# Kernel tuning notes

Measured on AMD Instinct MI355X. Metric: run time of the kernel, lower is better.

## Reference

```python
"""Hybrid parallel-head-group decoder layer (Hymba-style integration).

One trunk layer: adaLN-modulated RMSNorm -> ONE combined input projection whose
columns are partitioned into (a) sliding-window GQA with learned attention sinks
(gpt-oss style, window 128, banded 128-query blocks, NoPE) plus its SiLU gate path,
and (b) an S5 diagonal complex state-space branch (groups of 16 channels, each group
sharing one 64-dim complex diagonal state, ZOH discretisation, associative scan)
with D skip, GELU + half-GLU, plus its SiLU gate path. Branch outputs are RMS-normed,
gated, concatenated over head groups, sent through ONE output projection and added
to the residual through the adaLN gate. Final RMSNorm.

Inputs: x (BATCH, SEQ, D_MODEL) float32, c (BATCH, D_MODEL) float32, parameters.
Output: (BATCH, SEQ, D_MODEL).
"""
import math
import jax, jax.numpy as jnp
from jax import lax

D_MODEL = 2048
BATCH = 2
SEQ = 16384
DEPTH = 1

HEAD_DIM = 64
N_Q_HEADS = (3 * D_MODEL // 4) // HEAD_DIM
N_KV_HEADS = max(1, N_Q_HEADS // 8)
Q_PER_KV = N_Q_HEADS // N_KV_HEADS
ATTN_WIDTH = N_Q_HEADS * HEAD_DIM
KV_WIDTH = N_KV_HEADS * HEAD_DIM
WINDOW = 128
BLOCK = 128
SSM_GROUP = 16
SSM_WIDTH = D_MODEL - ATTN_WIDTH
N_SSM_GROUPS = SSM_WIDTH // SSM_GROUP
STATE = 64
SSM_CHUNK = 128
DT_MIN = 1e-3
DT_MAX = 1e-1
MIX_WIDTH = ATTN_WIDTH + SSM_WIDTH
IN_WIDTH = 2 * ATTN_WIDTH + 2 * KV_WIDTH + 2 * SSM_WIDTH
SPLITS = (ATTN_WIDTH,
          ATTN_WIDTH + KV_WIDTH,
          ATTN_WIDTH + 2 * KV_WIDTH,
          2 * ATTN_WIDTH + 2 * KV_WIDTH,
          2 * ATTN_WIDTH + 2 * KV_WIDTH + SSM_WIDTH)
EPS = 1e-5


def rms_norm(x, gain):
    xf = x.astype(jnp.float32)
    var = jnp.mean(xf * xf, axis=-1, keepdims=True)
    return (xf * lax.rsqrt(var + EPS) * gain.astype(jnp.float32)).astype(x.dtype)


def sliding_window_attention(q, k, v, sinks):
    b, s, _ = q.shape
    nb = s // BLOCK
    q = q.reshape(b, nb, BLOCK, N_KV_HEADS, Q_PER_KV, HEAD_DIM) * (HEAD_DIM ** -0.5)
    k = k.reshape(b, nb, BLOCK, N_KV_HEADS, HEAD_DIM)
    v = v.reshape(b, nb, BLOCK, N_KV_HEADS, HEAD_DIM)
    pad = ((0, 0), (1, 0), (0, 0), (0, 0), (0, 0))
    k_band = jnp.concatenate([jnp.pad(k[:, :-1], pad), k], axis=2)
    v_band = jnp.concatenate([jnp.pad(v[:, :-1], pad), v], axis=2)
    qi = jnp.arange(BLOCK)[:, None]
    kj = jnp.arange(2 * BLOCK)[None, :]
    rel = kj - BLOCK - qi
    band = (rel <= 0) & (rel > -WINDOW)
    sink_logits = sinks.astype(jnp.float32).reshape(N_KV_HEADS, Q_PER_KV)

    def block_fn(args):
        qb, kb, vb, blk = args
        mask = band & ((blk > 0) | (kj >= BLOCK))
        scores = jnp.einsum('bqhgd,bkhd->bhgqk', qb.astype(jnp.float32), kb.astype(jnp.float32))
        scores = jnp.where(mask, scores, -jnp.inf)
        sink = jnp.broadcast_to(sink_logits[None, :, :, None, None], scores.shape[:-1] + (1,))
        probs = jax.nn.softmax(jnp.concatenate([scores, sink], axis=-1), axis=-1)[..., :-1]
        return jnp.einsum('bhgqk,bkhd->bqhgd', probs.astype(vb.dtype), vb)

    out = lax.map(block_fn, (jnp.moveaxis(q, 1, 0), jnp.moveaxis(k_band, 1, 0),
                             jnp.moveaxis(v_band, 1, 0), jnp.arange(nb)))
    return jnp.moveaxis(out, 0, 1).reshape(b, s, ATTN_WIDTH)


def _complex_affine_combine(e1, e2):
    a1r, a1i, b1r, b1i = e1
    a2r, a2i, b2r, b2i = e2
    return (a2r * a1r - a2i * a1i,
            a2r * a1i + a2i * a1r,
            a2r * b1r - a2i * b1i + b2r,
            a2r * b1i + a2i * b1r + b2i)


def s5_ssm(u, lam_re, lam_im, log_step, b_re, b_im, c_re, c_im, d_skip):
    f32 = jnp.float32
    bsz, s, _ = u.shape
    uf = u.astype(f32).reshape(bsz, s, N_SSM_GROUPS, SSM_GROUP)
    lr, li = lam_re.astype(f32), lam_im.astype(f32)
    step = jnp.exp(log_step.astype(f32))[:, None]
    decay = jnp.exp(lr * step)
    abar_re, abar_im = decay * jnp.cos(li * step), decay * jnp.sin(li * step)
    den = lr * lr + li * li
    nr, ni = abar_re - 1.0, abar_im
    coef_re = (nr * lr + ni * li) / den
    coef_im = (ni * lr - nr * li) / den
    br, bi = b_re.astype(f32), b_im.astype(f32)
    bbar_re = coef_re[..., None] * br - coef_im[..., None] * bi
    bbar_im = coef_re[..., None] * bi + coef_im[..., None] * br
    cr, ci = c_re.astype(f32), c_im.astype(f32)
    nc = s // SSM_CHUNK
    u_chunks = jnp.moveaxis(uf.reshape(bsz, nc, SSM_CHUNK, N_SSM_GROUPS, SSM_GROUP), 1, 0)
    a_re = jnp.broadcast_to(abar_re, (bsz, SSM_CHUNK, N_SSM_GROUPS, STATE))
    a_im = jnp.broadcast_to(abar_im, (bsz, SSM_CHUNK, N_SSM_GROUPS, STATE))

    def chunk_fn(carry, uc):
        h0r, h0i = carry
        bu_re = jnp.einsum('btgc,gpc->btgp', uc, bbar_re)
        bu_im = jnp.einsum('btgc,gpc->btgp', uc, bbar_im)
        acc_r, acc_i, hr, hi = lax.associative_scan(
            _complex_affine_combine, (a_re, a_im, bu_re, bu_im), axis=1)
        hr, hi = (hr + acc_r * h0r[:, None] - acc_i * h0i[:, None],
                  hi + acc_r * h0i[:, None] + acc_i * h0r[:, None])
        y = jnp.einsum('btgp,gcp->btgc', hr, cr) - jnp.einsum('btgp,gcp->btgc', hi, ci)
        return (hr[:, -1], hi[:, -1]), y

    init = (jnp.zeros((bsz, N_SSM_GROUPS, STATE), f32), jnp.zeros((bsz, N_SSM_GROUPS, STATE), f32))
    _, y = lax.scan(chunk_fn, init, u_chunks)
    y = jnp.moveaxis(y, 0, 1).reshape(bsz, s, N_SSM_GROUPS, SSM_GROUP)
    y = y + d_skip.astype(f32).reshape(N_SSM_GROUPS, SSM_GROUP) * uf
    return y.reshape(bsz, s, SSM_WIDTH).astype(u.dtype)


def hybrid_layer(x, c, w_ada, b_ada, norm_gain, w_in, b_in, attn_sinks, attn_out_gain,
                 lam_re, lam_im, log_step, b_re, b_im, c_re, c_im, d_skip,
                 glu_w, glu_b, ssm_out_gain, w_out):
    mod = jax.nn.silu(c.astype(jnp.float32)) @ w_ada.astype(jnp.float32) + b_ada.astype(jnp.float32)
    shift, scale, gate = jnp.split(mod, 3, axis=-1)
    h = (rms_norm(x, norm_gain) * (1.0 + scale[:, None]) + shift[:, None]).astype(x.dtype)
    proj = h @ w_in + b_in
    q, k, v, z_attn, u_ssm, z_ssm = jnp.split(proj, SPLITS, axis=-1)
    attn = sliding_window_attention(q, k, v, attn_sinks)
    attn = rms_norm(attn, attn_out_gain) * jax.nn.silu(z_attn)
    ssm = jax.nn.gelu(s5_ssm(u_ssm, lam_re, lam_im, log_step, b_re, b_im, c_re, c_im, d_skip), approximate=False)
    ssm = ssm * jax.nn.sigmoid(ssm @ glu_w + glu_b)
    ssm = rms_norm(ssm, ssm_out_gain) * jax.nn.silu(z_ssm)
    mixed = jnp.concatenate([attn, ssm], axis=-1)
    out = mixed @ w_out
    return (x + gate[:, None].astype(x.dtype) * out).astype(x.dtype)


def setup_inputs(seed: int = 0) -> dict:
    key = jax.random.key(seed)
    ks = jax.random.split(key, 24)
    f32 = jnp.float32
    L, D, G, P = DEPTH, D_MODEL, N_SSM_GROUPS, STATE
    nrm = lambda k, shp, s: jax.random.normal(k, shp, f32) * s
    lam_im = jnp.broadcast_to(math.pi * jnp.arange(P, dtype=f32), (L, G, P))
    return {
        'x': nrm(ks[0], (BATCH, SEQ, D), 1.0),
        'c': nrm(ks[1], (BATCH, D), 1.0),
        'w_ada': nrm(ks[2], (L, D, 3 * D), 0.5 * D ** -0.5),
        'b_ada': nrm(ks[3], (L, 3 * D), 0.01),
        'norm_gain': 1.0 + nrm(ks[4], (L, D), 0.01),
        'w_in': nrm(ks[5], (L, D, IN_WIDTH), D ** -0.5),
        'b_in': nrm(ks[6], (L, IN_WIDTH), 0.01),
        'attn_sinks': nrm(ks[7], (L, N_Q_HEADS), 1.0),
        'attn_out_gain': 1.0 + nrm(ks[8], (L, ATTN_WIDTH), 0.01),
        'ssm_lambda_re': -0.5 + nrm(ks[9], (L, G, P), 0.01),
        'ssm_lambda_im': lam_im + 0.0 * nrm(ks[10], (L, G, P), 1.0) if False else lam_im + nrm(ks[10], (L, G, P), 0.01),
        'ssm_log_step': jax.random.uniform(ks[11], (L, G), f32, math.log(DT_MIN), math.log(DT_MAX)),
        'ssm_b_re': nrm(ks[12], (L, G, P, SSM_GROUP), (2 * SSM_GROUP) ** -0.5),
        'ssm_b_im': nrm(ks[13], (L, G, P, SSM_GROUP), (2 * SSM_GROUP) ** -0.5),
        'ssm_c_re': nrm(ks[14], (L, G, SSM_GROUP, P), P ** -0.5),
        'ssm_c_im': nrm(ks[15], (L, G, SSM_GROUP, P), P ** -0.5),
        'ssm_d': nrm(ks[16], (L, SSM_WIDTH), 1.0),
        'glu_w': nrm(ks[17], (L, SSM_WIDTH, SSM_WIDTH), SSM_WIDTH ** -0.5),
        'glu_b': nrm(ks[18], (L, SSM_WIDTH), 0.01),
        'ssm_out_gain': 1.0 + nrm(ks[19], (L, SSM_WIDTH), 0.01),
        'w_out': nrm(ks[20], (L, MIX_WIDTH, D), MIX_WIDTH ** -0.5),
        'final_gain': 1.0 + nrm(ks[21], (D,), 0.01),
    }


def reference(x, c, w_ada, b_ada, norm_gain, w_in, b_in, attn_sinks, attn_out_gain,
              ssm_lambda_re, ssm_lambda_im, ssm_log_step, ssm_b_re, ssm_b_im,
              ssm_c_re, ssm_c_im, ssm_d, glu_w, glu_b, ssm_out_gain, w_out, final_gain):
    h = x
    for l in range(DEPTH):
        h = hybrid_layer(h, c, w_ada[l], b_ada[l], norm_gain[l], w_in[l], b_in[l],
                         attn_sinks[l], attn_out_gain[l],
                         ssm_lambda_re[l], ssm_lambda_im[l], ssm_log_step[l],
                         ssm_b_re[l], ssm_b_im[l], ssm_c_re[l], ssm_c_im[l], ssm_d[l],
                         glu_w[l], glu_b[l], ssm_out_gain[l], w_out[l])
    return rms_norm(h, final_gain)
```

## Files before the change

kernel.hip:

```cpp
#include <hip/hip_runtime.h>
#include <hip/hip_cooperative_groups.h>
#include <cstdio>
#include <cstdint>
namespace cg = cooperative_groups;
#define MK_ONE_LAUNCH 1
namespace pg8 {
#define PG8_LAS __attribute__((address_space(3)))
typedef unsigned short bf16_t;
typedef short bf16x8 __attribute__((ext_vector_type(8)));
typedef float f32x4 __attribute__((ext_vector_type(4)));
typedef unsigned u32x4 __attribute__((ext_vector_type(4)));
constexpr int BM = 256, BK = 64, HALF = 128, HTB = HALF * BK * 2  , STAGE_BYTES = 8 * HTB, NXCD = 8, WGM = 8;

__host__ __device__ __forceinline__ int lds_byte(int r, int c) { const int st = (r >> 4) * 2 + (c >> 5), rr = r & 15, cc = c & 31, ob = rr * 64 + cc * 2; return st * 1024 + (ob ^ (((ob >> 9) & 1) << 5)); }
__host__ __device__ __forceinline__ void stage_rc(int b, int& R, int& C) { const int st = b / 1024, sb = b % 1024, swz = sb ^ (((sb >> 9) & 1) << 5); R = (st >> 1) * 16 + swz / 64; C = (st & 1) * 32 + (swz % 64) / 2; }
__host__ __device__ __forceinline__ int perm32(int rho) { const int n = rho >> 4, i = rho & 15; return 8 * (i >> 2) + 4 * n + (i & 3); }

struct Unit { int pm, pn; };
struct Gemm { const bf16_t* A; const bf16_t* Bt; int M, N, K; };

struct StaticOrder {
    int nM, nN, nwg, G, c;
    __host__ __device__ void init(int M, int N, int G_, int c_) { nM = M / BM; nN = N / BM; nwg = nM * nN; G = G_; c = c_; }
    __host__ __device__ bool next(int i, Unit& u) const {
// ... 465 lines not shown
            for (int i = 0; i < 8; ++i) ss[q] += (v[q][i][0] * v[q][i][0] + v[q][i][1] * v[q][i][1]) + (v[q][i][2] * v[q][i][2] + v[q][i][3] * v[q][i][3]);
#pragma unroll
        for (int q = 0; q < 2; ++q) {
            const float rstd = 1.0f / sqrtf(wave_sum(ss[q]) * (1.0f / DM) + EPSN);
            u32x2* o = (u32x2*)(hb + (size_t)(r + q) * DM) + lane;
#pragma unroll
            for (int i = 0; i < 8; ++i) { const f32x4 g4 = *(const LAS f32x4*)(gs + 4 * (lane + 64 * i)), s4 = *(const LAS f32x4*)(sh + 4 * (lane + 64 * i));
                const f32x4 h = v[q][i] * rstd * g4 + s4; u32x2 w; w.x = pkbf(h[0], h[1]); w.y = pkbf(h[2], h[3]); o[64 * i] = w; }
        }
    }
}

#define MFMA32(A, B, C) __builtin_amdgcn_mfma_f32_32x32x16_bf16(A, B, C, 0, 0, 0)
#define MFMA16(A, B, C) __builtin_amdgcn_mfma_f32_16x16x32_bf16(A, B, C, 0, 0, 0)
__device__ __forceinline__ void attn_unit(const Args& a, LAS unsigned char* lds, int b, int kvh, int qb, int tid, int wid, int lane) {
    const bf16_t* proj = (const bf16_t*)(a.ws + WS_PROJ); bf16_t* mixed = (bf16_t*)(a.ws + WS_HB); float* ssqa = (float*)(a.ws + WS_SSQA);
    const int r32 = lane & 31, hi = lane >> 5;
    LAS bf16_t* KS = (LAS bf16_t*)lds;
    LAS bf16_t* VT = (LAS bf16_t*)(lds + 36864);
    LAS bf16_t* OST = (LAS bf16_t*)(lds + 70656 + wid * 4608);
    LAS float* SSQ = (LAS float*)(lds + 107520);
    const long tok0 = (long)b * SEQ + qb * 128;
#pragma unroll
    for (int i = 0; i < 4; ++i) { const int id = tid + 512 * i, row = id >> 3, ch = id & 7;
        u32x4 v = (u32x4){0u, 0u, 0u, 0u};
        if (qb > 0 || row >= 128) v = *(const u32x4*)(proj + (size_t)(tok0 - 128 + row) * NP + COL_K + kvh * 64 + ch * 8);
        *(LAS u32x4*)(KS + row * 72 + ch * 8) = v; }
#pragma unroll
    for (int i = 0; i < 4; ++i) { const int id = tid + 512 * i, row = id & 255, ch = id >> 8;
        u32x4 v = (u32x4){0u, 0u, 0u, 0u};
        if (qb > 0 || row >= 128) v = *(const u32x4*)(proj + (size_t)(tok0 - 128 + row) * NP + COL_V + kvh * 64 + ch * 8);
#pragma unroll
        for (int e = 0; e < 8; ++e) VT[(ch * 8 + e) * 264 + row] = (bf16_t)((v[e >> 1] >> (16 * (e & 1))) & 0xffffu); }
    const int head = kvh * 8 + wid;
    bf16x8 qn[4];
#pragma unroll
    for (int ds = 0; ds < 4; ++ds) qn[ds] = *(const bf16x8*)(proj + (size_t)(tok0 + r32) * NP + COL_Q + head * 64 + 16 * ds + 8 * hi);
    __syncthreads();
    const float sink2 = a.in[7][head] * LOG2E;
    const int oc = (lane & 7) * 8;
    const f32x4 g0 = *(const f32x4*)(a.in[8] + head * 64 + oc), g1 = *(const f32x4*)(a.in[8] + head * 64 + oc + 4);
    const float NEG = -1.0e30f;
    for (int s = 0; s < 4; ++s) {
        bf16x8 qf[4];
#pragma unroll
        for (int ds = 0; ds < 4; ++ds) qf[ds] = qn[ds];
        if (s < 3) { const size_t qtok = (size_t)(tok0 + 32 * (s + 1) + r32);
#pragma unroll
            for (int ds = 0; ds < 4; ++ds) qn[ds] = *(const bf16x8*)(proj + qtok * NP + COL_Q + head * 64 + 16 * ds + 8 * hi); }
        u32x4 zp[4];
#pragma unroll
        for (int i = 0; i < 4; ++i) zp[i] = *(const u32x4*)(proj + (size_t)(tok0 + 32 * s + 8 * i + (lane >> 3)) * NP + COL_ZA + head * 64 + oc);
        f32x16 S[5];
#pragma unroll
        for (int j = 0; j < 5; ++j) { const int kb0 = 32 * (s + j); f32x16 acc = {};
#pragma unroll
            for (int ds = 0; ds < 4; ++ds) { const bf16x8 kf = *(const LAS bf16x8*)(KS + (kb0 + r32) * 72 + 16 * ds + 8 * hi); acc = MFMA32(kf, qf[ds], acc); }
            S[j] = acc; }
#pragma unroll
        for (int r = 0; r < 16; ++r) { const int kk = (r & 3) + 8 * (r >> 2) + 4 * hi; if (kk <= r32) S[0][r] = NEG; if (kk > r32) S[4][r] = NEG; }
        if (qb == 0) {
#pragma unroll
            for (int j = 0; j < 4; ++j) if (s + j < 4) {
#pragma unroll
                for (int r = 0; r < 16; ++r) S[j][r] = NEG; } }
        float m = NEG;
#pragma unroll
        for (int j = 0; j < 5; ++j)
#pragma unroll
            for (int r = 0; r < 16; ++r) m = fmaxf(m, S[j][r]);
        m = fmaxf(m, __shfl_xor(m, 32));
        float l = 0.f;
#pragma unroll
        for (int j = 0; j < 5; ++j)
#pragma unroll
            for (int r = 0; r < 16; ++r) { const float p = __builtin_amdgcn_exp2f(S[j][r] - m); S[j][r] = p; l += p; }
        l += __shfl_xor(l, 32); l += __builtin_amdgcn_exp2f(sink2 - m);
        f32x16 O[2]; O[0] = (f32x16){}; O[1] = (f32x16){};
#pragma unroll
        for (int j = 0; j < 5; ++j)
#pragma unroll
            for (int s2 = 0; s2 < 2; ++s2) {
                u32x4 pw; pw.x = pkbf(S[j][8 * s2 + 0], S[j][8 * s2 + 1]); pw.y = pkbf(S[j][8 * s2 + 2], S[j][8 * s2 + 3]); pw.z = pkbf(S[j][8 * s2 + 4], S[j][8 * s2 + 5]); pw.w = pkbf(S[j][8 * s2 + 6], S[j][8 * s2 + 7]);
                const bf16x8 pf = __builtin_bit_cast(bf16x8, pw);
                const int kv0 = 32 * (s + j) + 16 * s2 + 4 * hi;
#pragma unroll
                for (int dt = 0; dt < 2; ++dt) { const int d = 32 * dt + r32;
                    const u32x2 lo = *(const LAS u32x2*)(VT + d * 264 + kv0), hh = *(const LAS u32x2*)(VT + d * 264 + kv0 + 8);
                    const u32x4 vw = (u32x4){lo.x, lo.y, hh.x, hh.y};
                    O[dt] = MFMA32(__builtin_bit_cast(bf16x8, vw), pf, O[dt]); }
            }
        const float inv = 1.0f / l; float ss = 0.f;
#pragma unroll
        for (int dt = 0; dt < 2; ++dt)
#pragma unroll
            for (int r = 0; r < 16; ++r) { const float o = O[dt][r] * inv; O[dt][r] = o; ss += o * o; }
        ss += __shfl_xor(ss, 32);
        if (hi == 0) SSQ[wid * 128 + 32 * s + r32] = ss;
#pragma unroll
        for (int dt = 0; dt < 2; ++dt)
#pragma unroll
            for (int rg = 0; rg < 4; ++rg) { u32x2 w; w.x = pkbf(O[dt][4 * rg], O[dt][4 * rg + 1]); w.y = pkbf(O[dt][4 * rg + 2], O[dt][4 * rg + 3]);
                *(LAS u32x2*)(OST + r32 * 72 + 32 * dt + 8 * rg + 4 * hi) = w; }
        LDS_WAIT();
#pragma unroll
        for (int i = 0; i < 4; ++i) { const int row = 8 * i + (lane >> 3); const size_t tok = (size_t)(tok0 + 32 * s + row);
            const u32x4 o8 = *(const LAS u32x4*)(OST + row * 72 + oc);
            const u32x4 z8 = zp[i];
            u32x4 w;
            w.x = pkbf(bflo(o8.x) * g0[0] * bflo(z8.x), bfhi(o8.x) * g0[1] * bfhi(z8.x));
            w.y = pkbf(bflo(o8.y) * g0[2] * bflo(z8.y), bfhi(o8.y) * g0[3] * bfhi(z8.y));
            w.z = pkbf(bflo(o8.z) * g1[0] * bflo(z8.z), bfhi(o8.z) * g1[1] * bfhi(z8.z));
            w.w = pkbf(bflo(o8.w) * g1[2] * bflo(z8.w), bfhi(o8.w) * g1[3] * bfhi(z8.w));
#ifdef DBG_NO_ATTN
            w = (u32x4){0u, 0u, 0u, 0u};
#endif
            *(u32x4*)(mixed + tok * DM + head * 64 + oc) = w; }
        LDS_WAIT();
    }
    __syncthreads();
    if (tid < 128) { float t = 0.f;
#pragma unroll
        for (int w = 0; w < 8; ++w) t += SSQ[w * 128 + tid];
        ssqa[(size_t)kvh * MTOK + tok0 + tid] = t; }
    __syncthreads();
}

__device__ __forceinline__ f32x2 gelu_pk(f32x2 v) {
    const f32x2 av = __builtin_elementwise_abs(v), d = av * 0.2316418882f + 1.0f;
    f32x2 t; t.x = __builtin_amdgcn_rcpf(d.x); t.y = __builtin_amdgcn_rcpf(d.y);
    f32x2 q = t * 0.5307027145f + (-0.7265760135f); q = q * t + 0.7107068705f; q = q * t + (-0.142248368f); q = q * t + 0.127414796f; q = q * t;
    const f32x2 s = (v * v) * (-0.72134752044f);
    f32x2 e; e.x = __builtin_amdgcn_exp2f(s.x); e.y = __builtin_amdgcn_exp2f(s.y);
    const f32x2 mm = v * (q * e), r = v - mm;
    f32x2 o; o.x = v.x < 0.f ? mm.x : r.x; o.y = v.y < 0.f ? mm.y : r.y; return o;
}
template <bool FINAL>
__device__ __forceinline__ void ssm_unit(const Args& a, LAS unsigned char* lds, int b, int c64, int tid, int wid, int lane, int next_u = -1) {
    const bf16_t* proj = (const bf16_t*)(a.ws + WS_PROJ); bf16_t* mixed = (bf16_t*)(a.ws + WS_HB);
    const float* abar = (const float*)(a.ws + WS_ABAR); const bf16_t* Bcat = (const bf16_t*)(a.ws + WS_BCAT); const bf16_t* Ccat = (const bf16_t*)(a.ws + WS_CCAT);
    f32x2* Sc = (f32x2*)(a.ws + WS_SC); const f32x2* Hc = (const f32x2*)(a.ws + WS_HC);
    LAS bf16_t* BUF = (LAS bf16_t*)(lds + wid * 8704);
    LAS bf16_t* TILE = (LAS bf16_t*)(lds + 69632);
    LAS float* SSQ2 = (LAS float*)(lds + 136192);
    const size_t tok0 = (size_t)b * SEQ + 64 * c64;
    const int r32 = lane & 31, hi = lane >> 5, r16 = lane & 15, q4 = lane >> 4;
#if defined(PROBE_P5) && PROBE_P5 == 2
    for (int rp_ = 0; rp_ < (FINAL ? 2 : 1); ++rp_) {
    if (rp_) __syncthreads();
#else
    {
#endif
    if (!FINAL) {
#pragma unroll
    for (int i = 0; i < 8; ++i) { const int id = tid + 512 * i, row = id >> 6, ch = id & 63;
        *(LAS u32x4*)(TILE + row * 520 + ch * 8) = *(const u32x4*)(proj + (tok0 + row) * NP + COL_U + ch * 8); }
    }
    bf16x8 bcN[4], ccN[4]; f32x2 abN, h0N = {0.f, 0.f}; f32x4 d4N = {0.f, 0.f, 0.f, 0.f};
#define SSM_LOADC(G_) do { const int g_ = (G_); \
        _Pragma("unroll") for (int jt = 0; jt < 4; ++jt) bcN[jt] = *(const bf16x8*)(Bcat + ((size_t)(g_ * 128 + 32 * jt + r32) * 16 + 8 * hi)); \
        abN = *(const f32x2*)(abar + (size_t)(g_ * 64 + lane) * 2); \
        if (FINAL) { h0N = Hc[((size_t)(b * NCH + c64) * 32 + g_) * 64 + lane]; d4N = *(const f32x4*)(a.in[16] + g_ * 16 + 4 * q4); \
            _Pragma("unroll") for (int ks = 0; ks < 4; ++ks) ccN[ks] = *(const bf16x8*)(Ccat + ((size_t)(g_ * 16 + r16) * 128 + 32 * ks + 8 * q4)); } } while (0)
    SSM_LOADC(wid);
    __syncthreads();
    for (int gi = 0; gi < 4; ++gi) {
        const int g = wid + 8 * gi;
        bf16x8 bc[4], cc[4];
#pragma unroll
        for (int i = 0; i < 4; ++i) { bc[i] = bcN[i]; cc[i] = ccN[i]; }
        const float ar = abN[0], ai = abN[1]; float hr = h0N[0], hq = h0N[1]; const f32x4 d4 = d4N;
        const size_t sidx = ((size_t)(b * NCH + c64) * 32 + g) * 64 + lane;
        if (gi < 3) SSM_LOADC(g + 8);
        for (int hh = 0; hh < 2; ++hh) {
            const bf16x8 uf = *(const LAS bf16x8*)(TILE + (32 * hh + r32) * 520 + g * 16 + 8 * hi);
#pragma unroll
            for (int jt = 0; jt < 4; ++jt) { f32x16 d = {}; d = MFMA32(bc[jt], uf, d);
#pragma unroll
                for (int rg = 0; rg < 4; ++rg) { u32x2 w; w.x = pkbf(d[4 * rg], d[4 * rg + 1]); w.y = pkbf(d[4 * rg + 2], d[4 * rg + 3]);
                    *(LAS u32x2*)(BUF + r32 * 136 + 32 * jt + 8 * rg + 4 * hi) = w; } }
            LDS_WAIT();
#pragma unroll
            for (int t0 = 0; t0 < 32; t0 += 8) { unsigned v[8];
#pragma unroll
                for (int i = 0; i < 8; ++i) v[i] = *(const LAS unsigned*)(BUF + (t0 + i) * 136 + 2 * lane);
#pragma unroll
                for (int i = 0; i < 8; ++i) { const float bur = bflo(v[i]), bui = bfhi(v[i]);
                    const float nr = fmaf(ar, hr, fmaf(-ai, hq, bur)), ni = fmaf(ar, hq, fmaf(ai, hr, bui)); hr = nr; hq = ni;
                    if (FINAL) *(LAS unsigned*)(BUF + (t0 + i) * 136 + 2 * lane) = pkbf(hr, hq); } }
            if (FINAL) {
                LDS_WAIT();
#pragma unroll
                for (int tt = 0; tt < 2; ++tt) { f32x4 y = {};
#pragma unroll
                    for (int ks = 0; ks < 4; ++ks) { const bf16x8 hf = *(const LAS bf16x8*)(BUF + (16 * tt + r16) * 136 + 32 * ks + 8 * q4); y = MFMA16(cc[ks], hf, y); }
                    const int tl = 32 * hh + 16 * tt + r16;
                    const u32x2 u4 = *(const LAS u32x2*)(TILE + tl * 520 + g * 16 + 4 * q4);
                    const f32x2 ga = gelu_pk((f32x2){y[0] + d4[0] * bflo(u4.x), y[1] + d4[1] * bfhi(u4.x)}), gb = gelu_pk((f32x2){y[2] + d4[2] * bflo(u4.y), y[3] + d4[3] * bfhi(u4.y)});
                    u32x2 w; w.x = pkbf(ga.x, ga.y); w.y = pkbf(gb.x, gb.y);
                    *(LAS u32x2*)(TILE + tl * 520 + g * 16 + 4 * q4) = w; }
                LDS_WAIT();
            }
        }
        if (!FINAL) Sc[sidx] = (f32x2){hr, hq};
    }
    }
#undef SSM_LOADC
    if (!FINAL) __syncthreads();
    if (FINAL) {
        const bf16_t* glu = (const bf16_t*)(a.ws + WS_GLU);
        __syncthreads();
#if defined(PROBE_P5) && PROBE_P5 == 3
        for (int i = tid; i < 64 * 65; i += 512) ((LAS u32x4*)lds)[i] = ((const LAS u32x4*)(lds + 69632))[i];
        __syncthreads();
        _Pragma("nounroll") for (int rp3_ = 0; rp3_ < a.ph_hi - 5; ++rp3_) {
        if (rp3_) { for (int i = tid; i < 64 * 65; i += 512) ((LAS u32x4*)(lds + 69632))[i] = ((const LAS u32x4*)lds)[i]; __syncthreads(); }
#else
        {
#endif
        f32x16 acc[2][2];
#pragma unroll
        for (int i = 0; i < 2; ++i)
#pragma unroll
            for (int j = 0; j < 2; ++j) acc[i][j] = (f32x16){};
        const int nb = 64 * wid;
        bf16x8 gA0[4][2], gA1[4][2];
        const bf16_t* gl0 = glu + (size_t)(nb + r32) * SW + 8 * hi;
#define GLU_LOAD(BUFV, c) do { _Pragma("unroll") for (int k4 = 0; k4 < 4; ++k4) { BUFV[k4][0] = *(const bf16x8*)(gl0 + 16 * (4 * (c) + k4)); BUFV[k4][1] = *(const bf16x8*)(gl0 + 32 * SW + 16 * (4 * (c) + k4)); } } while (0)
#define GLU_MMA(BUFV, c) do { _Pragma("unroll") for (int k4 = 0; k4 < 4; ++k4) { const int ks = 4 * (c) + k4; bf16x8 bf[2]; \
            _Pragma("unroll") for (int tt = 0; tt < 2; ++tt) bf[tt] = *(const LAS bf16x8*)(TILE + (32 * tt + r32) * 520 + 16 * ks + 8 * hi); \
            _Pragma("unroll") for (int nt = 0; nt < 2; ++nt) _Pragma("unroll") for (int tt = 0; tt < 2; ++tt) acc[nt][tt] = MFMA32(BUFV[k4][nt], bf[tt], acc[nt][tt]); } } while (0)
#if defined(PROBE_P5) && PROBE_P5 == 1
        for (int rp_ = 0; rp_ < 2; ++rp_) {
        for (int i = 0; i < 2; ++i) for (int j = 0; j < 2; ++j) acc[i][j] = (f32x16){};
#else
        {
#endif
        GLU_LOAD(gA0, 0);
#pragma unroll 1
        for (int c = 0; c < 8; c += 2) {
            GLU_LOAD(gA1, c + 1);
            asm volatile("" ::: "memory");
            GLU_MMA(gA0, c);
            if (c + 2 < 8) GLU_LOAD(gA0, c + 2);
            asm volatile("" ::: "memory");
            GLU_MMA(gA1, c + 1);
        }
        }
#undef GLU_LOAD
#undef GLU_MMA
#pragma unroll
        for (int tt = 0; tt < 2; ++tt) { const int t = 32 * tt + r32; float ss = 0.f;
#pragma unroll
            for (int nt = 0; nt < 2; ++nt)
#pragma unroll
                for (int rg = 0; rg < 4; ++rg) { const int n0 = nb + 32 * nt + 8 * rg + 4 * hi;
                    const u32x2 s4 = *(const LAS u32x2*)(TILE + t * 520 + n0); const f32x4 b4 = *(const f32x4*)(a.in[18] + n0);
                    const float sv[4] = {bflo(s4.x), bfhi(s4.x), bflo(s4.y), bfhi(s4.y)};
#pragma unroll
                    for (int e = 0; e < 4; ++e) { const float gl = acc[nt][tt][4 * rg + e] + b4[e]; const float gv = sv[e] * __builtin_amdgcn_rcpf(1.0f + __builtin_amdgcn_exp2f(-LOG2E * gl));
                        acc[nt][tt][4 * rg + e] = gv; ss += gv * gv; } }
            ss += __shfl_xor(ss, 32);
            if (hi == 0) SSQ2[wid * 64 + t] = ss; }
        u32x4 zpre[8];
#pragma unroll
        for (int i = 0; i < 8; ++i) { const int id = tid + 512 * i, row = id >> 6, ch = id & 63; zpre[i] = *(const u32x4*)(proj + (tok0 + row) * NP + COL_ZS + ch * 8); }
        __syncthreads();
#pragma unroll
        for (int tt = 0; tt < 2; ++tt) { const int t = 32 * tt + r32; float tot = 0.f;
#pragma unroll
            for (int w = 0; w < 8; ++w) tot += SSQ2[w * 64 + t];
            const float* sq = (const float*)(a.ws + WS_SSQA) + tok0 + t;
            const float rstd = sqrtf((((sq[0] + sq[MTOK]) + sq[2 * MTOK]) * (1.0f / AW) + EPSN) / (tot * (1.0f / SW) + EPSN));
#pragma unroll
            for (int nt = 0; nt < 2; ++nt)
#pragma unroll
                for (int rg = 0; rg < 4; ++rg) { const int n0 = nb + 32 * nt + 8 * rg + 4 * hi; const f32x4 g4 = *(const f32x4*)(a.in[19] + n0);
                    u32x2 w; w.x = pkbf(acc[nt][tt][4 * rg] * rstd * g4[0], acc[nt][tt][4 * rg + 1] * rstd * g4[1]); w.y = pkbf(acc[nt][tt][4 * rg + 2] * rstd * g4[2], acc[nt][tt][4 * rg + 3] * rstd * g4[3]);
                    *(LAS u32x2*)(TILE + t * 520 + n0) = w; } }
        __syncthreads();
#pragma unroll
        for (int i = 0; i < 8; ++i) { const int id = tid + 512 * i, row = id >> 6, ch = id & 63;
            const u32x4 o8 = *(const LAS u32x4*)(TILE + row * 520 + ch * 8);
            const u32x4 z8 = zpre[i];
            u32x4 w;
            w.x = pkbf(bflo(o8.x) * bflo(z8.x), bfhi(o8.x) * bfhi(z8.x)); w.y = pkbf(bflo(o8.y) * bflo(z8.y), bfhi(o8.y) * bfhi(z8.y));
            w.z = pkbf(bflo(o8.z) * bflo(z8.z), bfhi(o8.z) * bfhi(z8.z)); w.w = pkbf(bflo(o8.w) * bflo(z8.w), bfhi(o8.w) * bfhi(z8.w));
#ifdef DBG_NO_SSM
            w = (u32x4){0u, 0u, 0u, 0u};
#endif
#ifdef DBG_SAN_SSM
            { unsigned* wp = (unsigned*)&w; for (int e = 0; e < 4; ++e) { unsigned x = wp[e]; if ((x & 0x7f80u) == 0x7f80u) x &= 0xffff0000u; if ((x & 0x7f800000u) == 0x7f800000u) x &= 0xffffu; wp[e] = x; } }
#endif
            *(u32x4*)(mixed + (tok0 + row) * DM + AW + ch * 8) = w; }
        __syncthreads();
        if (next_u >= 0) { const size_t tokn = (size_t)(next_u / NCH) * SEQ + 64 * (next_u % NCH);
#pragma unroll
            for (int i = 0; i < 8; ++i) { const int id = tid + 512 * i, row = id >> 6, ch = id & 63;
                *(LAS u32x4*)(TILE + row * 520 + ch * 8) = *(const u32x4*)(proj + (tokn + row) * NP + COL_U + ch * 8); } }
        }
    }
}

__device__ __forceinline__ void phase_carry(const Args& a, LAS unsigned char* lds, int blk, int wid, int lane) {
    if (blk >= NB * 32) return;
    const int b = blk >> 5, g = blk & 31;
    const f32x2 aa = *(const f32x2*)((const float*)(a.ws + WS_A64) + (size_t)(g * 64 + lane) * 2);
    const f32x2* Sc = (const f32x2*)(a.ws + WS_SC); f32x2* Hc = (f32x2*)(a.ws + WS_HC);
    LAS f32x2* E = (LAS f32x2*)lds;
    const size_t base = ((size_t)(b * NCH + 32 * wid) * 32 + g) * 64 + lane;
    f32x2 s[32];
#pragma unroll
    for (int i = 0; i < 32; ++i) s[i] = Sc[base + (size_t)i * 2048];
    float hr = 0.f, hq = 0.f;
#pragma unroll
    for (int i = 0; i < 32; ++i) { const float sr = s[i][0], si = s[i][1]; s[i] = (f32x2){hr, hq};
        const float nr = fmaf(aa[0], hr, fmaf(-aa[1], hq, sr)), ni = fmaf(aa[0], hq, fmaf(aa[1], hr, si)); hr = nr; hq = ni; }
    E[wid * 64 + lane] = (f32x2){hr, hq};
    float pr = aa[0], pi = aa[1];
#pragma unroll
    for (int q = 0; q < 5; ++q) { const float tr = pr * pr - pi * pi, ti = 2.0f * pr * pi; pr = tr; pi = ti; }
    __syncthreads();
    float cr = 0.f, ci = 0.f;
    for (int v = 0; v < wid; ++v) { const f32x2 e = E[v * 64 + lane]; const float nr = fmaf(pr, cr, fmaf(-pi, ci, e[0])), ni = fmaf(pr, ci, fmaf(pi, cr, e[1])); cr = nr; ci = ni; }
#pragma unroll
    for (int i = 0; i < 32; ++i) { Hc[base + (size_t)i * 2048] = (f32x2){s[i][0] + cr, s[i][1] + ci};
        const float nr = aa[0] * cr - aa[1] * ci, ni = aa[0] * ci + aa[1] * cr; cr = nr; ci = ni; }
    __syncthreads();
}

__device__ __forceinline__ void phase_final(const Args& a, int G, int blk, int wid, int lane) {
    const float* ssqo = (const float*)(a.ws + WS_SSQO); const float* fg = a.in[21]; float* out = a.out;
    f32x4 g4[8];
#pragma unroll
    for (int i = 0; i < 8; ++i) g4[i] = *((const f32x4*)fg + lane + 64 * i);
    for (int r = blk * 8 + wid; r < MTOK; r += G * 8) {
        float s = lane < 32 ? ssqo[(size_t)lane * MTOK + r] : 0.f;
        const float rstd = 1.0f / sqrtf(wave_sum(s) * (1.0f / DM) + EPSN);
        f32x4* o = (f32x4*)(out + (size_t)r * DM) + lane;
#pragma unroll
        for (int i = 0; i < 8; ++i) { const f32x4 v = o[64 * i]; o[64 * i] = v * rstd * g4[i]; }
    }
}

__global__ void __launch_bounds__(512, 2) mk_fwd(Args a) {
    extern __shared__ __attribute__((aligned(16))) unsigned char lds_raw[];
    LAS unsigned char* lds = (LAS unsigned char*)lds_raw;
    cg::grid_group grid = cg::this_grid();
    const int tid = threadIdx.x, lane = tid & 63, wid = __builtin_amdgcn_readfirstlane(tid >> 6);
    const int G = gridDim.x, blk = blockIdx.x;
    const int lo = a.ph_lo, hi_ph = a.ph_hi;
    if (tid < 16) ((LAS unsigned*)(lds + LDS_ST_OFF))[tid] = 0u;
    __syncthreads();
    XcdBarrier bar = xcd_barrier_post((unsigned*)(a.ws + WS_BAR), (volatile LAS unsigned*)(lds + LDS_ST_OFF));
    if (hi_ph > 1000) grid.sync();
#define IN(k) (lo <= (k) && (k) < hi_ph)
#define SEAM(k) do { if ((k) + 1 < hi_ph) xcd_barrier(bar); } while (0)
#ifndef REPMASK
#define REPMASK 0
#endif
#define NREP(k) (((REPMASK >> (k)) & 1) ? 2 : 1)
    if (IN(0)) for (int rep_ = 0; rep_ < NREP(0); ++rep_) { if (rep_) xcd_barrier(bar);
#ifndef OFF_P0
        phase0(a, lds, G, blk, tid, wid, lane);
#endif
        SEAM(0); }
#ifdef EXTRA_SYNCS
    for (int es_ = 0; es_ < EXTRA_SYNCS; ++es_) xcd_barrier(bar);
#endif
    if (IN(1)) for (int rep_ = 0; rep_ < NREP(1); ++rep_) { if (rep_) xcd_barrier(bar);
#ifndef OFF_P1
        phase1(a, lds, G, blk, tid, wid, lane);
#endif
        SEAM(1); }
    if (IN(2)) for (int rep_ = 0; rep_ < NREP(2); ++rep_) { if (rep_) xcd_barrier(bar);
#ifndef OFF_P2
        pg8::Gemm g{(const bf16_t*)(a.ws + WS_HB), (const bf16_t*)(a.ws + WS_WIN), MTOK, NP, DM}; pg8::StaticOrder S; S.init(MTOK, NP, G, blk);
        pg8::EpiProj E{(bf16_t*)(a.ws + WS_PROJ), NP, (const float*)(a.ws + WS_BIASP), QSCALE};
        pg8::gemm_phase<pg8::EpiProj, pg8::StaticOrder, true, true>(lds, g, S, E);
#endif
        SEAM(2); }
    if (IN(3)) for (int rep_ = 0; rep_ < NREP(3); ++rep_) { if (rep_) xcd_barrier(bar);
        constexpr int NATT = NB * 3 * (SEQ / 128), NSSM = NB * NCH;
#ifndef OFF_P3A
        for (int L = blk; L < NATT; L += G) { const int qb = L % (SEQ / 128), r = L / (SEQ / 128), kvh = r % 3, b = r / 3; attn_unit(a, lds, b, kvh, qb, tid, wid, lane); }
#endif
#ifndef OFF_P3B
        for (int u = blk; u < NSSM; u += G) ssm_unit<false>(a, lds, u / NCH, u % NCH, tid, wid, lane);
#endif
        SEAM(3); }
    if (IN(4)) for (int rep_ = 0; rep_ < NREP(4); ++rep_) { if (rep_) xcd_barrier(bar);
#ifndef OFF_P4
        phase_carry(a, lds, blk, wid, lane);
#endif
        if (blk < NB * NCH) {
            const bf16_t* proj = (const bf16_t*)(a.ws + WS_PROJ); const size_t tok0 = (size_t)(blk / NCH) * SEQ + 64 * (blk % NCH);
#pragma unroll
            for (int i = 0; i < 8; ++i) { const int id = tid + 512 * i, row = id >> 6, ch = id & 63;
                *(LAS u32x4*)((LAS bf16_t*)(lds + 69632) + row * 520 + ch * 8) = *(const u32x4*)(proj + (tok0 + row) * NP + COL_U + ch * 8); }
        }
        SEAM(4); }
    if (IN(5)) for (int rep_ = 0; rep_ < NREP(5); ++rep_) { if (rep_) xcd_barrier(bar);
#ifndef OFF_P5
        for (int u = blk; u < NB * NCH; u += G) ssm_unit<true>(a, lds, u / NCH, u % NCH, tid, wid, lane, (u + G < NB * NCH) ? u + G : -1);
#endif
        SEAM(5); }
    if (IN(6)) for (int rep_ = 0; rep_ < NREP(6); ++rep_) { if (rep_) xcd_barrier(bar);
#ifndef OFF_P6
        pg8::Gemm g{(const bf16_t*)(a.ws + WS_HB), (const bf16_t*)(a.ws + WS_WOUT), MTOK, DM, DM};
#if MK_FUSE_FINAL
        pg8::OutOrder S{blk};
        pg8::EpiOutFused E{a.in[0], a.out, (const float*)(a.ws + WS_GATE), (const float*)(a.ws + WS_SSQA), a.in[21], (float*)(a.ws + WS_XSLOT), (unsigned*)(a.ws + WS_PCNT), MTOK, DM, SEQ};
        pg8::gemm_phase<pg8::EpiOutFused, pg8::OutOrder, true, true>(lds, g, S, E);
#else
        pg8::StaticOrder S; S.init(MTOK, DM, G, blk);
        pg8::EpiOut E{a.in[0], a.out, (const float*)(a.ws + WS_GATE), (const float*)(a.ws + WS_SSQA), (float*)(a.ws + WS_SSQO), MTOK, DM, SEQ};
        pg8::gemm_phase<pg8::EpiOut, pg8::StaticOrder, true, true>(lds, g, S, E);
#endif
#endif
        SEAM(6); }
    if (IN(7)) {
#if !defined(OFF_P7) && !MK_FUSE_FINAL
        phase_final(a, G, blk, wid, lane);
#endif
    }
#undef IN
#undef SEAM
}

extern "C" void kernel_launch(void* const* d_in, const int* in_sizes, int n_in, void* d_out, int out_size, void* d_ws, size_t ws_size, hipStream_t stream) {
    static int grid = 0;
    if (grid == 0) {
        int dev = 0, cus = 0, per_cu = 0;
        if (n_in != 22 || ws_size < WS_END) { fprintf(stderr, "kernel_launch: unexpected n_in %d / ws_size %zu\n", n_in, ws_size); grid = -1; return; }
        (void)hipGetDevice(&dev); (void)hipDeviceGetAttribute(&cus, hipDeviceAttributeMultiprocessorCount, dev);
        if (hipFuncSetAttribute((const void*)mk_fwd, hipFuncAttributeMaxDynamicSharedMemorySize, LDS_BYTES) != hipSuccess) { fprintf(stderr, "kernel_launch: hipFuncSetAttribute failed\n"); grid = -1; return; }
        if (hipOccupancyMaxActiveBlocksPerMultiprocessor(&per_cu, (const void*)mk_fwd, 512, LDS_BYTES) != hipSuccess || per_cu < 1) { fprintf(stderr, "kernel_launch: occupancy query gave %d\n", per_cu); per_cu = 1; (void)hipGetLastError(); }
        grid = cus * per_cu;
        while (grid > 0 && (MTOK % grid != 0 || SEQ % (MTOK / grid) != 0)) --grid;
    }
    if (grid <= 0) return;
#if MK_FUSE_FINAL
    if (grid != 256) { fprintf(stderr, "kernel_launch: the fused final-norm epilogue needs a 256-workgroup grid, got %d\n", grid); return; }
#endif
    (void)hipMemsetAsync((unsigned char*)d_ws + WS_BAR, 0, 16384 + 32768, stream);
    Args a{};
    for (int i = 0; i < 22; ++i) a.in[i] = (const float*)d_in[i];
    a.out = (float*)d_out; a.ws = (unsigned char*)d_ws;
#if MK_ONE_LAUNCH
    a.ph_lo = 0; a.ph_hi = NPHASE;
    void* args[] = {&a};
    hipError_t e = hipLaunchCooperativeKernel((const void*)mk_fwd, dim3(grid), dim3(512), args, LDS_BYTES, stream);
    if (e != hipSuccess) fprintf(stderr, "cooperative launch failed: %s (grid %d)\n", hipGetErrorString(e), grid);
#else
    for (int p = 0; p < NPHASE; ++p) { a.ph_lo = p; a.ph_hi = p + 1; hipLaunchKernelGGL(mk_fwd, dim3(grid), dim3(512), LDS_BYTES, stream, a); }
#endif
}
```

Before: 1.149 ms.

## Replace SSM local-scan unit with per-wave two-group MFMA scan computing only chunk-end states

Phase 3B now uses a new ssm_local_unit2 in place of ssm_unit<false>. In it, each wave loads its u-tiles straight from global into registers and computes B·u with MFMA for two state groups at once. It stages the bf16 results in a per-wave LDS region, then runs two interleaved complex recurrences and writes only the final chunk state to the carry buffer. The aim is to skip the block-wide LDS staging and output work of the full unit, since only the carries are needed here, and to add independent instruction streams to the serial scan. The cost is more register pressure, a bf16 rounding of the B·u intermediates, and an added __syncthreads after the loop.

```diff
diff --git a/kernel.hip b/kernel.hip
--- a/kernel.hip
+++ b/kernel.hip
@@ -791,6 +791,52 @@
     }
 }
 
+__device__ __forceinline__ void ssm_local_unit2(const Args& a, LAS unsigned char* lds, int b, int c64, int wid, int lane) {
+    const bf16_t* proj = (const bf16_t*)(a.ws + WS_PROJ);
+    const float* abar = (const float*)(a.ws + WS_ABAR); const bf16_t* Bcat = (const bf16_t*)(a.ws + WS_BCAT);
+    f32x2* Sc = (f32x2*)(a.ws + WS_SC);
+    LAS bf16_t* BA = (LAS bf16_t*)(lds + wid * 17408);
+    LAS bf16_t* BB = BA + 32 * 136;
+    const size_t tok0 = (size_t)b * SEQ + 64 * c64;
+    const int r32 = lane & 31, hi = lane >> 5;
+    bf16x8 uf[4][2];
+#pragma unroll
+    for (int gi = 0; gi < 4; ++gi)
+#pragma unroll
+        for (int hh = 0; hh < 2; ++hh) uf[gi][hh] = *(const bf16x8*)(proj + (tok0 + 32 * hh + r32) * NP + COL_U + (wid + 8 * gi) * 16 + 8 * hi);
+#pragma unroll
+    for (int pr = 0; pr < 2; ++pr) {
+        const int gA = wid + 16 * pr, gB = gA + 8;
+        bf16x8 bcA[4], bcB[4];
+#pragma unroll
+        for (int jt = 0; jt < 4; ++jt) { bcA[jt] = *(const bf16x8*)(Bcat + ((size_t)(gA * 128 + 32 * jt + r32) * 16 + 8 * hi)); bcB[jt] = *(const bf16x8*)(Bcat + ((size_t)(gB * 128 + 32 * jt + r32) * 16 + 8 * hi)); }
+        const f32x2 aA = *(const f32x2*)(abar + (size_t)(gA * 64 + lane) * 2), aB = *(const f32x2*)(abar + (size_t)(gB * 64 + lane) * 2);
+        float hrA = 0.f, hqA = 0.f, hrB = 0.f, hqB = 0.f;
+#pragma unroll
+        for (int hh = 0; hh < 2; ++hh) {
+#pragma unroll
+            for (int jt = 0; jt < 4; ++jt) { f32x16 dA = {}, dB = {}; dA = MFMA32(bcA[jt], uf[2 * pr][hh], dA); dB = MFMA32(bcB[jt], uf[2 * pr + 1][hh], dB);
+#pragma unroll
+                for (int rg = 0; rg < 4; ++rg) { u32x2 w; w.x = pkbf(dA[4 * rg], dA[4 * rg + 1]); w.y = pkbf(dA[4 * rg + 2], dA[4 * rg + 3]);
+                    *(LAS u32x2*)(BA + r32 * 136 + 32 * jt + 8 * rg + 4 * hi) = w;
+                    u32x2 x; x.x = pkbf(dB[4 * rg], dB[4 * rg + 1]); x.y = pkbf(dB[4 * rg + 2], dB[4 * rg + 3]);
+                    *(LAS u32x2*)(BB + r32 * 136 + 32 * jt + 8 * rg + 4 * hi) = x; } }
+            LDS_WAIT();
+#pragma unroll
+            for (int t0 = 0; t0 < 32; t0 += 8) { unsigned vA[8], vB[8];
+#pragma unroll
+                for (int i = 0; i < 8; ++i) { vA[i] = *(const LAS unsigned*)(BA + (t0 + i) * 136 + 2 * lane); vB[i] = *(const LAS unsigned*)(BB + (t0 + i) * 136 + 2 * lane); }
+#pragma unroll
+                for (int i = 0; i < 8; ++i) {
+                    const float nrA = fmaf(aA[0], hrA, fmaf(-aA[1], hqA, bflo(vA[i]))), niA = fmaf(aA[0], hqA, fmaf(aA[1], hrA, bfhi(vA[i]))); hrA = nrA; hqA = niA;
+                    const float nrB = fmaf(aB[0], hrB, fmaf(-aB[1], hqB, bflo(vB[i]))), niB = fmaf(aB[0], hqB, fmaf(aB[1], hrB, bfhi(vB[i]))); hrB = nrB; hqB = niB; } }
+            LDS_WAIT();
+        }
+        Sc[((size_t)(b * NCH + c64) * 32 + gA) * 64 + lane] = (f32x2){hrA, hqA};
+        Sc[((size_t)(b * NCH + c64) * 32 + gB) * 64 + lane] = (f32x2){hrB, hqB};
+    }
+}
+
 __device__ __forceinline__ void phase_carry(const Args& a, LAS unsigned char* lds, int blk, int wid, int lane) {
     if (blk >= NB * 32) return;
     const int b = blk >> 5, g = blk & 31;
@@ -875,7 +921,8 @@
         for (int L = blk; L < NATT; L += G) { const int qb = L % (SEQ / 128), r = L / (SEQ / 128), kvh = r % 3, b = r / 3; attn_unit(a, lds, b, kvh, qb, tid, wid, lane); }
 #endif
 #ifndef OFF_P3B
-        for (int u = blk; u < NSSM; u += G) ssm_unit<false>(a, lds, u / NCH, u % NCH, tid, wid, lane);
+        for (int u = blk; u < NSSM; u += G) ssm_local_unit2(a, lds, u / NCH, u % NCH, wid, lane);
+        __syncthreads();
 #endif
         SEAM(3); }
     if (IN(4)) for (int rep_ = 0; rep_ < NREP(4); ++rep_) { if (rep_) xcd_barrier(bar);
```

New measurement: 1.147 ms. Within noise of the previous version (-0.2%).
